# Performance work log

Hardware: AMD Instinct MI355X
Metric: run time of the kernel (lower is better)

Reference implementation:

```python
"""Hybrid streaming-encoder trunk: DEPTH layers, each with parallel head groups (Hymba style).

Every layer computes
  h = h + RMSNorm_post(W_o [DiffAttn | GLA | MultiPool](RMSNorm_pre(h) W_in))
  h = h + RMSNorm_post(W_down( GeGLU( causal_dwconv3( RMSNorm_pre(h) W_up ))))
All token mixers are chunk-causal with CHUNK = 64 frames.

Inputs:  x (BATCH, SEQ, D_MODEL) float32 plus per-layer stacked parameters.
Output:  (BATCH, SEQ, D_MODEL).
"""
import math
import jax, jax.numpy as jnp
from jax import lax
import numpy as np

D_MODEL = 4096
BATCH = 2
SEQ = 4096
DEPTH = 2

CHUNK = 64
Q_BLOCK = 128
EPS = 1e-6
A_HEADS = 8
A_DH = 128
A_WIDTH = A_HEADS * 2 * A_DH
B_HEADS = 4
B_DK = 128
B_DV = 256
B_WIDTH = B_HEADS * B_DV
GATE_RANK = 16
GATE_TAU = 16.0
POOL_WINDOWS = (2, 4, 8, 16)
N_POOL = len(POOL_WINDOWS)
POOL_CH = 256
C_WIDTH = N_POOL * POOL_CH
MIX_WIDTH = A_WIDTH + B_WIDTH + C_WIDTH
IN_SIZES = (A_WIDTH, A_WIDTH, A_WIDTH,
            B_HEADS * B_DK, B_HEADS * B_DK,
            B_WIDTH, B_WIDTH,
            GATE_RANK,
            C_WIDTH)
IN_COLS = int(sum(IN_SIZES))
IN_SPLITS = [int(s) for s in np.cumsum(IN_SIZES)[:-1]]
D_FF = 11008
CONV_K = 3


def rmsnorm(x, g):
    xf = x.astype(jnp.float32)
    y = xf * lax.rsqrt(jnp.mean(xf * xf, axis=-1, keepdims=True) + EPS)
    return (y * g.astype(jnp.float32)).astype(x.dtype)


def alibi_slopes(n_heads):
    return 2.0 ** (-8.0 * jnp.arange(1, n_heads + 1, dtype=jnp.float32) / n_heads)


def diff_attention(q, k, v, lam):
    """q, k: (B,S,H,2,DH); v: (B,S,H,2*DH); lam scalar. Block-causal chunk mask + ALiBi."""
    B, S, H = q.shape[0], q.shape[1], q.shape[2]
    E = v.shape[-1]
    scale = 1.0 / math.sqrt(A_DH)
    slopes = alibi_slopes(H)
    kpos = jnp.arange(S)
    kchunk = kpos // CHUNK
    k1, k2 = k[..., 0, :], k[..., 1, :]

    def block(i):
        start = i * Q_BLOCK
        qb = lax.dynamic_slice_in_dim(q, start, Q_BLOCK, axis=1)
        qpos = start + jnp.arange(Q_BLOCK)
        allowed = kchunk[None, :] <= (qpos // CHUNK)[:, None]
        dist = jnp.abs(qpos[:, None] - kpos[None, :]).astype(jnp.float32)
        bias = jnp.where(allowed[None], -slopes[:, None, None] * dist[None], -jnp.inf)

        def probs(qh, kh):
            s = jnp.einsum('bqhd,bkhd->bhqk', qh, kh).astype(jnp.float32) * scale + bias
            return jax.nn.softmax(s, axis=-1)

        attn = probs(qb[..., 0, :], k1) - lam * probs(qb[..., 1, :], k2)
        return jnp.einsum('bhqk,bkhe->bqhe', attn.astype(v.dtype), v)

    out = lax.map(block, jnp.arange(S // Q_BLOCK))
    return out.transpose(1, 0, 2, 3, 4).reshape(B, S, H, E)


def gla(q, k, v, log_a):
    """Chunked gated linear attention. q,k,log_a: (B,S,H,DK); v: (B,S,H,DV). Causal per frame."""
    dtype = v.dtype
    B, S, H, DK = q.shape
    DV = v.shape[-1]
    nc = S // CHUNK

    def to_chunks(t):
        return t.astype(jnp.float32).reshape(B, nc, CHUNK, H, t.shape[-1]).transpose(1, 0, 3, 2, 4)

    causal = jnp.tril(jnp.ones((CHUNK, CHUNK), dtype=bool))

    def step(state, inp):
        qc, kc, vc, gc = inp
        b = jnp.cumsum(gc, axis=2)
        diff = b[:, :, :, None, :] - b[:, :, None, :, :]
        decay = jnp.exp(jnp.where(causal[None, None, :, :, None], diff, -jnp.inf))
        a = jnp.einsum('bhtd,bhsd,bhtsd->bhts', qc, kc, decay)
        o = jnp.einsum('bhts,bhse->bhte', a, vc) + jnp.einsum('bhtd,bhde->bhte', qc * jnp.exp(b), state)
        b_last = b[:, :, -1:, :]
        new_state = jnp.exp(b_last[:, :, 0, :])[..., None] * state + \
            jnp.einsum('bhsd,bhse->bhde', kc * jnp.exp(b_last - b), vc)
        return new_state, o

    init = jnp.zeros((B, H, DK, DV), jnp.float32)
    _, o = lax.scan(step, init, (to_chunks(q), to_chunks(k), to_chunks(v), to_chunks(log_a)))
    return o.transpose(1, 0, 3, 2, 4).reshape(B, S, H, DV).astype(dtype)


def pool_mixer(u, w_pool, scale):
    """u (B,S,C_WIDTH): per group trailing mean over window w minus the token, group linear, channel scale."""
    B, S, _ = u.shape
    uf = u.astype(jnp.float32).reshape(B, S, N_POOL, POOL_CH)
    cs = jnp.concatenate([jnp.zeros((B, 1, N_POOL, POOL_CH), jnp.float32),
                          jnp.cumsum(uf, axis=1)], axis=1)
    hi = jnp.arange(1, S + 1)
    outs = []
    for g, w in enumerate(POOL_WINDOWS):
        lo = jnp.maximum(hi - w, 0)
        cnt = (hi - lo).astype(jnp.float32)
        win_sum = cs[:, 1:, g, :] - jnp.take(cs[:, :, g, :], lo, axis=1)
        outs.append(win_sum / cnt[None, :, None] - uf[:, :, g, :])
    d = jnp.stack(outs, axis=2).astype(u.dtype)
    y = jnp.einsum('bsgc,gcd->bsgd', d, w_pool).reshape(B, S, C_WIDTH)
    return y * scale


def causal_dwconv(z, w, b):
    """z (B,S,C), w (CONV_K,C), b (C): left-padded depthwise conv over positions."""
    S = z.shape[1]
    zp = jnp.pad(z, ((0, 0), (CONV_K - 1, 0), (0, 0)))
    y = b
    for t in range(CONV_K):
        y = y + zp[:, t:t + S] * w[t]
    return y


def setup_inputs(seed: int = 0) -> dict:
    key = jax.random.key(seed)
    ks = jax.random.split(key, 24)
    f32 = jnp.float32
    nrm = lambda k, shape, s: jax.random.normal(k, shape, f32) * s
    gain = lambda k, shape: 1.0 + 0.02 * jax.random.normal(k, shape, f32)
    L = DEPTH
    return {
        "x": nrm(ks[0], (BATCH, SEQ, D_MODEL), 1.0),
        "w_in": nrm(ks[1], (L, D_MODEL, IN_COLS), D_MODEL ** -0.5),
        "w_gate_lr2": nrm(ks[2], (L, GATE_RANK, B_HEADS * B_DK), GATE_RANK ** -0.5),
        "b_gate": nrm(ks[3], (L, B_HEADS * B_DK), 0.1),
        "lam_q1": nrm(ks[4], (L, A_DH), 0.1),
        "lam_k1": nrm(ks[5], (L, A_DH), 0.1),
        "lam_q2": nrm(ks[6], (L, A_DH), 0.1),
        "lam_k2": nrm(ks[7], (L, A_DH), 0.1),
        "g_subln": gain(ks[8], (L, 2 * A_DH)),
        "g_gla": gain(ks[9], (L, B_WIDTH)),
        "w_pool": nrm(ks[10], (L, N_POOL, POOL_CH, POOL_CH), POOL_CH ** -0.5),
        "pool_scale": gain(ks[11], (L, C_WIDTH)),
        "w_o": nrm(ks[12], (L, MIX_WIDTH, D_MODEL), MIX_WIDTH ** -0.5),
        "w_up": nrm(ks[13], (L, D_MODEL, 2 * D_FF), D_MODEL ** -0.5),
        "w_conv": nrm(ks[14], (L, CONV_K, 2 * D_FF), CONV_K ** -0.5),
        "b_conv": nrm(ks[15], (L, 2 * D_FF), 0.01),
        "w_down": nrm(ks[16], (L, D_FF, D_MODEL), D_FF ** -0.5),
        "g_pre_mix": gain(ks[17], (L, D_MODEL)),
        "g_post_mix": gain(ks[18], (L, D_MODEL)),
        "g_pre_ffn": gain(ks[19], (L, D_MODEL)),
        "g_post_ffn": gain(ks[20], (L, D_MODEL)),
    }


def reference(x, w_in, w_gate_lr2, b_gate, lam_q1, lam_k1, lam_q2, lam_k2, g_subln, g_gla,
              w_pool, pool_scale, w_o, w_up, w_conv, b_conv, w_down,
              g_pre_mix, g_post_mix, g_pre_ffn, g_post_ffn):
    B, S, _ = x.shape
    h = x
    for l in range(DEPTH):
        hn = rmsnorm(h, g_pre_mix[l])
        u = hn @ w_in[l]
        qa, ka, va, qb, kb, vb, gb, zlr, uc = jnp.split(u, IN_SPLITS, axis=-1)

        lam_init = 0.8 - 0.6 * math.exp(-0.3 * l)
        lam = (jnp.exp(jnp.sum(lam_q1[l].astype(jnp.float32) * lam_k1[l].astype(jnp.float32)))
               - jnp.exp(jnp.sum(lam_q2[l].astype(jnp.float32) * lam_k2[l].astype(jnp.float32)))
               + lam_init)
        oa = diff_attention(qa.reshape(B, S, A_HEADS, 2, A_DH),
                            ka.reshape(B, S, A_HEADS, 2, A_DH),
                            va.reshape(B, S, A_HEADS, 2 * A_DH), lam)
        oa = (rmsnorm(oa, g_subln[l]) * (1.0 - lam_init)).reshape(B, S, A_WIDTH)

        log_a = jax.nn.log_sigmoid(
            (zlr @ w_gate_lr2[l] + b_gate[l]).astype(jnp.float32)) / GATE_TAU
        ob = gla(qb.reshape(B, S, B_HEADS, B_DK) * (B_DK ** -0.5),
                 kb.reshape(B, S, B_HEADS, B_DK),
                 vb.reshape(B, S, B_HEADS, B_DV),
                 log_a.reshape(B, S, B_HEADS, B_DK))
        ob = rmsnorm(ob, g_gla[l].reshape(B_HEADS, B_DV)).reshape(B, S, B_WIDTH) * jax.nn.silu(gb)

        oc = pool_mixer(uc, w_pool[l], pool_scale[l])

        mix = jnp.concatenate([oa, ob, oc], axis=-1) @ w_o[l]
        h = h + rmsnorm(mix, g_post_mix[l])

        hn = rmsnorm(h, g_pre_ffn[l])
        z = causal_dwconv(hn @ w_up[l], w_conv[l], b_conv[l])
        gate, val = jnp.split(z, 2, axis=-1)
        f = (jax.nn.gelu(gate, approximate=True) * val) @ w_down[l]
        h = h + rmsnorm(f, g_post_ffn[l])
    return h
```

## Files before the change

### kernel.hip

```cpp
#ifndef MK_ONE_LAUNCH
#define MK_ONE_LAUNCH 1
#endif
#ifndef MK_DOUBLE_PHASE
#define MK_DOUBLE_PHASE (-1)
#endif
#include <hip/hip_runtime.h>
#include <stdint.h>
#include <stdio.h>

typedef unsigned short bf16_t;
typedef short bf16x8 __attribute__((ext_vector_type(8)));
typedef float f32x4 __attribute__((ext_vector_type(4)));
typedef float f32x16 __attribute__((ext_vector_type(16)));

constexpr int D = 4096, SEQ = 4096, M = 8192, DEPTH = 2;
constexpr int NIN = 10256, DFF = 11008, NUP = 22016;
constexpr int UNW = 7168, UTW = 3072;
constexpr float EPS = 1e-6f;
constexpr int UN_QA = 0, UN_KA = 2048, UN_QB = 4096, UN_KB = 4608, UN_GB = 5120, UN_UC = 6144;
constexpr int SRC_QA = 0, SRC_KA = 2048, SRC_VA = 4096, SRC_QB = 6144, SRC_KB = 6656, SRC_VB = 7168, SRC_GB = 8192, SRC_ZLR = 9216, SRC_UC = 9232;

constexpr size_t MiB = 1u << 20;
constexpr size_t WS_CTL = 0;
constexpr size_t WS_W0 = 1 * MiB;
// ... 180 lines not shown
    for (int d = 0; d < 128; ++d) S[d] = 0.f;
    for (int t = 0; t < SEQ; ++t) {
        const size_t tok = (size_t)b * SEQ + t;
        if (e < 128) {
            float x = bg[h * 128 + e];
#pragma unroll
            for (int r = 0; r < 16; ++r) x += ZLR[tok * 16 + r] * w2[r * 512 + h * 128 + e];
            const float ls = fminf(x, 0.f) - log1pf(expf(-fabsf(x)));
            sa[e] = expf(ls * (1.f / 16.f));
            sk[e] = bf2f(UN[tok * UNW + UN_KB + h * 128 + e]);
            sq[e] = bf2f(UN[tok * UNW + UN_QB + h * 128 + e]) * 0.08838834764831845f;
        }
        __syncthreads();
        const float v = bf2f(UT[(size_t)(2048 + h * 256 + e) * M + tok]);
        float o = 0.f;
#pragma unroll
        for (int d = 0; d < 128; ++d) { S[d] = sa[d] * S[d] + sk[d] * v; o += sq[d] * S[d]; }
        const float ws = wave_sum(o * o);
        if ((e & 63) == 0) red[e >> 6] = ws;
        __syncthreads();
        const float ms = (red[0] + red[1] + red[2] + red[3]) * (1.f / 256.f);
        const float g = bf2f(UN[tok * UNW + UN_GB + h * 256 + e]);
        const float out = o * rsqrtf(ms + EPS) * ggla[h * 256 + e] * (g / (1.f + expf(-g)));
        MIX[tok * D + 2048 + h * 256 + e] = f2bf(out);
    }
}

__global__ void k_pool_d(const bf16_t* UN, bf16_t* DP) {
    const int idx = blockIdx.x * 256 + threadIdx.x, c = idx & 1023, tok = idx >> 10, t = tok & (SEQ - 1), g = c >> 8, w = 2 << g;
    const int lo = (t + 1 - w) > 0 ? (t + 1 - w) : 0;
    float s = 0.f;
    for (int j = lo; j <= t; ++j) s += bf2f(UN[(size_t)(tok - t + j) * UNW + UN_UC + c]);
    DP[(size_t)tok * 1024 + c] = f2bf(s / (float)(t + 1 - lo) - bf2f(UN[(size_t)tok * UNW + UN_UC + c]));
}

__device__ __forceinline__ float gelu_tanh(float x) { const float u = 0.7978845608028654f * (x + 0.044715f * x * x * x); return 0.5f * x * (1.f + tanhf(u)); }
__global__ void k_convglu(const bf16_t* Z, const float* wc, const float* bc, bf16_t* F) {
    const size_t idx = (size_t)blockIdx.x * 256 + threadIdx.x; const int c = (int)(idx % DFF); const size_t tok = idx / DFF; const int t = (int)(tok & (SEQ - 1));
    float gte = bc[c], val = bc[c + DFF];
#pragma unroll
    for (int j = 0; j < 3; ++j) { const int tt = t - 2 + j; if (tt >= 0) { const size_t r = (tok - 2 + j) * (size_t)NUP;
        gte += wc[j * NUP + c] * bf2f(Z[r + c]); val += wc[j * NUP + c + DFF] * bf2f(Z[r + c + DFF]); } }
    F[tok * DFF + c] = f2bf(gelu_tanh(gte) * val);
}


#define LAS __attribute__((address_space(3)))
#define GAS __attribute__((address_space(1)))
typedef unsigned u32x4 __attribute__((ext_vector_type(4)));
typedef unsigned u32x2 __attribute__((ext_vector_type(2)));
typedef float f32x2 __attribute__((ext_vector_type(2)));
typedef GAS unsigned gu32;
#define RLX_AGENT __ATOMIC_RELAXED, __HIP_MEMORY_SCOPE_AGENT
constexpr size_t OFF_WZ = 370 * MiB + 512 * 1024;
constexpr int RING_BYTES = 141312, LDSCTL_OFF = RING_BYTES, MISC_OFF = LDSCTL_OFF + 320, LDS_BYTES = 147456;
constexpr int CW_BAR = 4096, CW_KMAX = 8192, CW_QUEUE = 12288;
constexpr size_t CTL_ZERO_BYTES = 64 * 1024;

__device__ __forceinline__ unsigned cvt_pk_bf16(float lo, float hi) { unsigned r; asm volatile("v_cvt_pk_bf16_f32 %0, %1, %2" : "=v"(r) : "v"(lo), "v"(hi)); return r; }

#define XB_TMO      128
#define XB_XCNT(j)  (256  + 64 * (j))
#define XB_XSUB(j)  (1280 + 64 * (j))
#define XB_XGEN(j)  (2304 + 64 * (j))
#define XB_TOP      3328
#define XB_TOPGEN   3392
#define XCD_BAR_WORDS 3456
#define XB_SPIN_CAP (1u << 18)
__device__ __forceinline__ unsigned xb_ld(unsigned* p)              { return __hip_atomic_load(p, __ATOMIC_RELAXED, __HIP_MEMORY_SCOPE_AGENT); }
__device__ __forceinline__ unsigned xb_add(unsigned* p, unsigned v) { return __hip_atomic_fetch_add(p, v, __ATOMIC_RELAXED, __HIP_MEMORY_SCOPE_AGENT); }
__device__ __forceinline__ unsigned xb_xcc_id() { return (unsigned)__builtin_amdgcn_s_getreg((3 << 11) | 20) & 0xFu; }
#define XB_SPIN(cond, bar) do { unsigned _sp = 0; while (cond) { __builtin_amdgcn_s_sleep(1); \
    if ((++_sp & 255u) == 0u) { if (xb_ld(&(bar)[XB_TMO])) break; if (_sp > XB_SPIN_CAP) { atomicAdd(&(bar)[XB_TMO], 1u); break; } } } } while (0)
struct XcdBarrier { unsigned* bar; unsigned x; volatile LAS unsigned* st; };
__device__ __forceinline__ XcdBarrier xcd_barrier_post(unsigned* bar, volatile LAS unsigned* st) {
    XcdBarrier b; b.bar = bar; b.x = xb_xcc_id(); b.st = st;
    if (threadIdx.x == 0) (void)xb_add(&bar[XB_XCNT(b.x)], 1u);
    return b;
}
__device__ __forceinline__ void xcd_barrier_complete(unsigned* bar, unsigned x, unsigned& nloc, unsigned& nx) {
    const unsigned G = gridDim.x * gridDim.y * gridDim.z;
    unsigned sum, cnt, mine, sp = 0u;
    for (;;) {
        sum = 0u; cnt = 0u; mine = 0u;
#pragma unroll
        for (unsigned j = 0; j < 16; ++j) { const unsigned c = xb_ld(&bar[XB_XCNT(j)]); sum += c; cnt += (c > 0u) ? 1u : 0u; mine = (j == x) ? c : mine; }
        if (sum == G) break;
        __builtin_amdgcn_s_sleep(1);
        if ((++sp & 255u) == 0u) { if (xb_ld(&bar[XB_TMO])) break; if (sp > XB_SPIN_CAP) { atomicAdd(&bar[XB_TMO], 1u); break; } }
    }
    nloc = mine > 0u ? mine : 1u; nx = cnt > 0u ? cnt : 1u;
}
__device__ __forceinline__ void xcd_barrier(const XcdBarrier& b) {
    asm volatile("s_waitcnt vmcnt(0)" ::: "memory");
    __syncthreads();
    if (threadIdx.x == 0) {
        unsigned* bar = b.bar;
        __builtin_amdgcn_s_waitcnt(0);
        unsigned nloc = b.st[0], nx = b.st[1];
        if (nloc == 0u) { xcd_barrier_complete(bar, b.x, nloc, nx); b.st[0] = nloc; b.st[1] = nx; }
        const unsigned old = xb_add(&bar[XB_XSUB(b.x)], 1u);
        const unsigned gen = old / nloc;
        if (old + 1u == (gen + 1u) * nloc) {
            __builtin_amdgcn_fence(__ATOMIC_RELEASE, "agent");
            asm volatile("s_waitcnt vmcnt(0)" ::: "memory");
            const unsigned og = xb_add(&bar[XB_TOP], 1u);
// ... 17 lines not shown
__host__ __device__ __forceinline__ int lds_byte(int r, int c) { const int st = (r >> 4) * 2 + (c >> 5), rr = r & 15, cc = c & 31, ob = rr * 64 + cc * 2; return st * 1024 + (ob ^ (((ob >> 9) & 1) << 5)); }
__host__ __device__ __forceinline__ void stage_rc(int b, int& R, int& C) { const int st = b / 1024, sb = b % 1024, swz = sb ^ (((sb >> 9) & 1) << 5); R = (st >> 1) * 16 + swz / 64; C = (st & 1) * 32 + (swz % 64) / 2; }
__host__ __device__ __forceinline__ int perm32(int rho) { const int n = rho >> 4, i = rho & 15; return 8 * (i >> 2) + 4 * n + (i & 3); }

struct Unit { int pm, pn, kind; };
struct Gemm { const bf16_t* A[2]; const bf16_t* Bt[2]; int lda, ldb, K; };

__device__ __forceinline__ void tile_of(int wgid, int nM, int nN, int& pm, int& pn) {
    const int nwg = nM * nN; { const int q = nwg / NXCD, r = nwg % NXCD, xcd = wgid % NXCD, off = wgid / NXCD; wgid = (xcd < r ? xcd * (q + 1) : r * (q + 1) + (xcd - r) * q) + off; }
    const int nig = WGM * nN, gid = wgid / nig, fm = gid * WGM, gsz = (nM - fm) < WGM ? (nM - fm) : WGM;
    pm = fm + ((wgid % nig) % gsz); pn = (wgid % nig) / gsz;
}
struct Order2 {
    int nM0, nN0, nM1, nN1, G, c;
    __device__ __forceinline__ bool next(int i, Unit& u) const {
        const int L = i * G + c, n0 = nM0 * nN0;
        if (L < n0) { u.kind = 0; tile_of(L, nM0, nN0, u.pm, u.pn); return true; }
        if (L < n0 + nM1 * nN1) { u.kind = 1; tile_of(L - n0, nM1, nN1, u.pm, u.pn); return true; }
        return false;
    }
    __device__ __forceinline__ void a_ready(const Unit&) const {}
    __device__ __forceinline__ void done(const Unit&) const {}
};

struct EpiBf16 {
    static constexpr bool PERM = true;
    bf16_t* O[2]; int ldc[2];
    __device__ __forceinline__ void operator()(const f32x4 (&acc)[2][2][4][2], const Unit& u, int wr, int wc, int fr, int fq) const {
        const int row0 = u.pm * BM + wr * 64 + fr, col0 = u.pn * BM + wc * 32 + 8 * fq;
        bf16_t* base = u.kind ? O[1] : O[0]; const int ld = u.kind ? ldc[1] : ldc[0];
#pragma unroll
        for (int ai = 0; ai < 2; ++ai)
#pragma unroll
            for (int m = 0; m < 4; ++m) { bf16_t* rowp = base + (size_t)(row0 + ai * HALF + m * 16) * ld + col0;
#pragma unroll
                for (int bj = 0; bj < 2; ++bj) { const f32x4 v0 = acc[ai][bj][m][0], v1 = acc[ai][bj][m][1];
                    u32x4 w; w.x = cvt_pk_bf16(v0[0], v0[1]); w.y = cvt_pk_bf16(v0[2], v0[3]); w.z = cvt_pk_bf16(v1[0], v1[1]); w.w = cvt_pk_bf16(v1[2], v1[3]);
                    *(u32x4*)(rowp + bj * HALF) = w; } }
    }
};
struct EpiF32 {
    static constexpr bool PERM = false;
    float* C; int ldc;
    __device__ __forceinline__ void operator()(const f32x4 (&acc)[2][2][4][2], const Unit& u, int wr, int wc, int fr, int fq) const {
        const int row0 = u.pm * BM + wr * 64 + fr, col0 = u.pn * BM + wc * 32 + 4 * fq;
#pragma unroll
        for (int ai = 0; ai < 2; ++ai)
#pragma unroll
            for (int m = 0; m < 4; ++m) { float* rowp = C + (size_t)(row0 + ai * HALF + m * 16) * ldc + col0;
#pragma unroll
                for (int bj = 0; bj < 2; ++bj)
#pragma unroll
                    for (int n = 0; n < 2; ++n) *(f32x4*)(rowp + bj * HALF + n * 16) = acc[ai][bj][m][n]; }
    }
};

template <class Epi, class Sched, bool ALIGN_EPI, bool SP2>
__device__ __forceinline__ void gemm_phase(LAS unsigned char* lds, const Gemm g, const Sched& S, const Epi& E) {
    int tid = threadIdx.x; asm volatile("" : "+v"(tid));
    const int wid = __builtin_amdgcn_readfirstlane(tid >> 6), lane = tid & 63, wr = wid >> 2, wc = wid & 3, fr = lane & 15, fq = lane >> 4;
    const int K = g.K, nt = K / BK;
    unsigned voffA[2], voffB[2];
#pragma unroll
    for (int i = 0; i < 2; ++i) { int R, C; stage_rc(tid * 16 + i * 8192, R, C); const int Rb = Epi::PERM ? ((R & ~31) + perm32(R & 31)) : R;
        voffA[i] = (unsigned)(R * g.lda + C) * 2u; voffB[i] = (unsigned)(Rb * g.ldb + C) * 2u; }
    const size_t kstep = (size_t)(BK * 2);
    const size_t hstepA = (size_t)HALF * g.lda * 2, hstepB = (size_t)HALF * g.ldb * 2;
    const size_t tstepA = 2 * hstepA, tstepB = 2 * hstepB;
    const unsigned ldsw = (unsigned)wid * 1024u;
    const int aoff = lds_byte(wr * 64 + fr, fq * 8), boff = lds_byte(wc * 32 + fr, fq * 8);
#define PG8_SA(b, h) (((b) * 2 + (h)) * HTB)
#define PG8_SB(b, h) ((4 + (b) * 2 + (h)) * HTB)
#define PG8_STAGE(bufoff, gbase, voff) do { _Pragma("unroll") for (int _i = 0; _i < 2; ++_i) \
        __builtin_amdgcn_global_load_lds((const unsigned*)((const char*)(gbase) + (voff)[_i]), (LAS unsigned*)(lds + (bufoff) + ldsw + _i * 8192), 16, 0, 0); } while (0)
#define PG8_LDA(dst, b, h) do { _Pragma("unroll") for (int m = 0; m < 4; ++m) _Pragma("unroll") for (int k = 0; k < 2; ++k) dst[m][k] = *(const LAS bf16x8*)(lds + PG8_SA(b, h) + aoff + m * 2048 + k * 1024); } while (0)
#define PG8_LDB(dst, b, h) do { _Pragma("unroll") for (int n = 0; n < 2; ++n) _Pragma("unroll") for (int k = 0; k < 2; ++k) dst[n][k] = *(const LAS bf16x8*)(lds + PG8_SB(b, h) + boff + n * 2048 + k * 1024); } while (0)
#define PG8_MMA(ai, bj, At, Bt) do { __builtin_amdgcn_s_setprio(1); _Pragma("unroll") for (int m = 0; m < 4; ++m) _Pragma("unroll") for (int n = 0; n < 2; ++n) _Pragma("unroll") for (int k = 0; k < 2; ++k) \
        acc[ai][bj][m][n] = __builtin_amdgcn_mfma_f32_16x16x32_bf16(Bt[n][k], At[m][k], acc[ai][bj][m][n], 0, 0, 0); __builtin_amdgcn_s_setprio(0); } while (0)
#define PG8_WAIT_V(n) asm volatile("s_waitcnt vmcnt(" #n ")" ::: "memory")
#define PG8_WAIT_L(n) asm volatile("s_waitcnt lgkmcnt(" #n ")" ::: "memory")
#define PG8_BAR __builtin_amdgcn_s_barrier()
#define PG8_SCHED __builtin_amdgcn_sched_barrier(0)
    Unit cur, nxt; int ui = 0;
    if (!S.next(0, cur)) return;
    f32x4 acc[2][2][4][2];
#pragma unroll
    for (int a = 0; a < 2; ++a)
#pragma unroll
        for (int b = 0; b < 2; ++b)
#pragma unroll
            for (int m = 0; m < 4; ++m)
#pragma unroll
                for (int n = 0; n < 2; ++n) acc[a][b][m][n] = (f32x4){0.f, 0.f, 0.f, 0.f};
    bf16x8 At[4][2], B0[2][2], B1[2][2];
    const char* cA = (const char*)(cur.kind ? g.A[1] : g.A[0]) + (size_t)cur.pm * tstepA; const char* cB = (const char*)(cur.kind ? g.Bt[1] : g.Bt[0]) + (size_t)cur.pn * tstepB;
    S.a_ready(cur);
    if constexpr (SP2) {
        PG8_STAGE(PG8_SB(0, 0), cB, voffB); PG8_STAGE(PG8_SB(0, 1), cB + hstepB, voffB); PG8_STAGE(PG8_SA(0, 0), cA, voffA); PG8_STAGE(PG8_SA(0, 1), cA + hstepA, voffA);
        if (wr == 1) PG8_BAR;
        PG8_WAIT_V(2); PG8_BAR;
        PG8_STAGE(PG8_SB(1, 0), cB + kstep, voffB); PG8_STAGE(PG8_SA(1, 0), cA + kstep, voffA); PG8_STAGE(PG8_SB(1, 1), cB + hstepB + kstep, voffB);
        PG8_WAIT_V(6); PG8_BAR;
    } else {
        PG8_STAGE(PG8_SB(0, 0), cB, voffB); PG8_STAGE(PG8_SA(0, 0), cA, voffA); PG8_STAGE(PG8_SB(0, 1), cB + hstepB, voffB); PG8_STAGE(PG8_SA(0, 1), cA + hstepA, voffA);
        if (wr == 1) PG8_BAR;
        PG8_WAIT_V(4); PG8_BAR;
// ... 401 lines not shown
    f32x4 hv[16];
    const f32x4* src = (const f32x4*)((X ? X : H) + (size_t)row * D) + lane;
#pragma unroll
    for (int j = 0; j < 16; ++j) hv[j] = src[64 * j];
    if (Y) {
        const u32x2* yp = (const u32x2*)(Y + (size_t)row * D) + lane;
        f32x4 yv[16]; float s = 0.f;
#pragma unroll
        for (int j = 0; j < 16; ++j) { const u32x2 w = yp[64 * j]; yv[j] = (f32x4){__uint_as_float(w.x << 16), __uint_as_float(w.x & 0xffff0000u), __uint_as_float(w.y << 16), __uint_as_float(w.y & 0xffff0000u)}; s += yv[j].x * yv[j].x + yv[j].y * yv[j].y + yv[j].z * yv[j].z + yv[j].w * yv[j].w; }
        const float rs = rsqrtf(wave_sum(s) * (1.f / D) + EPS);
#pragma unroll
        for (int j = 0; j < 16; ++j) { const f32x4 g = ((const f32x4*)gpost)[lane + 64 * j]; hv[j] += yv[j] * rs * g; }
    }
    if (X || Y) {
        f32x4* hp = (f32x4*)(H + (size_t)row * D) + lane;
#pragma unroll
        for (int j = 0; j < 16; ++j) hp[64 * j] = hv[j];
    }
    if (gnext) {
        float s = 0.f;
#pragma unroll
        for (int j = 0; j < 16; ++j) s += hv[j].x * hv[j].x + hv[j].y * hv[j].y + hv[j].z * hv[j].z + hv[j].w * hv[j].w;
        const float rs = rsqrtf(wave_sum(s) * (1.f / D) + EPS);
        u32x2* op = (u32x2*)(HN + (size_t)row * D) + lane;
#pragma unroll
        for (int j = 0; j < 16; ++j) { const f32x4 g = ((const f32x4*)gnext)[lane + 64 * j]; const f32x4 v = hv[j] * rs * g;
            u32x2 o; o.x = cvt_pk_bf16(v.x, v.y); o.y = cvt_pk_bf16(v.z, v.w); op[64 * j] = o; }
    }
}

__device__ __forceinline__ void zlr_rows(const bf16_t* HN, const bf16_t* WZ, float* ZLR, int rb, LAS unsigned char* lds, int tid, int wave, int lane) {
    const int r = lane & 31, h = lane >> 5;
    f32x16 acc;
#pragma unroll
    for (int e = 0; e < 16; ++e) acc[e] = 0.f;
    const bf16_t* ap = HN + (size_t)(rb * 32 + r) * D + wave * 512 + 8 * h;
    const bf16_t* bp = WZ + (size_t)r * D + wave * 512 + 8 * h;
#pragma unroll 8
    for (int k = 0; k < 512; k += 16) acc = __builtin_amdgcn_mfma_f32_32x32x16_bf16(*(const bf16x8*)(ap + k), *(const bf16x8*)(bp + k), acc, 0, 0, 0);
    LAS float* red = (LAS float*)lds;
    if (r < 16) {
#pragma unroll
        for (int e = 0; e < 16; ++e) red[(wave * 32 + (e & 3) + 8 * (e >> 2) + 4 * h) * 16 + r] = acc[e];
    }
    __syncthreads();
    { const int row = tid >> 4, n = tid & 15; float s = 0.f;
#pragma unroll
      for (int w = 0; w < 8; ++w) s += red[(w * 32 + row) * 16 + n];
      ZLR[(size_t)(rb * 32 + row) * 16 + n] = s; }
    __syncthreads();
}


__device__ __forceinline__ void knorm_rows(const bf16_t* UN, unsigned* KMAX, int rb, LAS unsigned char* lds, int tid) {
    const int row = tid >> 4, hm = tid & 15; const size_t tok = (size_t)rb * 32 + row;
    const bf16_t* kp = UN + tok * UNW + UN_KA + hm * 128; float s = 0.f;
#pragma unroll
    for (int c = 0; c < 16; ++c) { const bf16x8 v = *(const bf16x8*)(kp + 8 * c);
#pragma unroll
        for (int e = 0; e < 8; ++e) { const float x = bf2f((bf16_t)v[e]); s += x * x; } }
    LAS float* red = (LAS float*)lds;
    red[hm * 33 + row] = sqrtf(s);
    __syncthreads();
    if (tid < 16) { float m = 0.f;
#pragma unroll
        for (int r2 = 0; r2 < 32; ++r2) m = fmaxf(m, red[tid * 33 + r2]);
        const int b = (int)(((size_t)rb * 32) >> 12), tile = (int)((((size_t)rb * 32) & (SEQ - 1)) >> 6);
        __hip_atomic_fetch_max(KMAX + (b * 16 + tid) * 64 + tile, __float_as_uint(m), __ATOMIC_RELAXED, __HIP_MEMORY_SCOPE_AGENT); }
    __syncthreads();
}
__device__ __forceinline__ float gelu_tanh_fast(float x) { const float u = 1.5957691216057308f * (x + 0.044715f * x * x * x); return x / (1.f + __expf(-u)); }
__device__ __forceinline__ void conv_run(const bf16_t* Z, const float* wc, const float* bc, bf16_t* F, int run, int tid) {
    const size_t t0 = (size_t)run * 32; const bool first = ((run * 32) & (SEQ - 1)) == 0;
    for (int oc = tid; oc < DFF / 8; oc += 512) {
        const int c0 = oc * 8;
        float wg[3][8], wv[3][8], bg[8], bv[8];
#pragma unroll
        for (int j = 0; j < 3; ++j)
#pragma unroll
            for (int q = 0; q < 2; ++q) { const f32x4 a = *(const f32x4*)(wc + (size_t)j * NUP + c0 + 4 * q), b = *(const f32x4*)(wc + (size_t)j * NUP + DFF + c0 + 4 * q);
#pragma unroll
                for (int e = 0; e < 4; ++e) { wg[j][4 * q + e] = a[e]; wv[j][4 * q + e] = b[e]; } }
#pragma unroll
        for (int q = 0; q < 2; ++q) { const f32x4 a = *(const f32x4*)(bc + c0 + 4 * q), b = *(const f32x4*)(bc + DFF + c0 + 4 * q);
#pragma unroll
            for (int e = 0; e < 4; ++e) { bg[4 * q + e] = a[e]; bv[4 * q + e] = b[e]; } }
        float g2[8], g1[8], v2[8], v1[8];
        if (first) {
#pragma unroll
            for (int e = 0; e < 8; ++e) { g2[e] = 0.f; g1[e] = 0.f; v2[e] = 0.f; v1[e] = 0.f; }
        } else {
            const bf16x8 a2 = *(const bf16x8*)(Z + (t0 - 2) * NUP + c0), a1 = *(const bf16x8*)(Z + (t0 - 1) * NUP + c0), b2 = *(const bf16x8*)(Z + (t0 - 2) * NUP + DFF + c0), b1 = *(const bf16x8*)(Z + (t0 - 1) * NUP + DFF + c0);
#pragma unroll
            for (int e = 0; e < 8; ++e) { g2[e] = bf2f((bf16_t)a2[e]); g1[e] = bf2f((bf16_t)a1[e]); v2[e] = bf2f((bf16_t)b2[e]); v1[e] = bf2f((bf16_t)b1[e]); }
        }
#pragma unroll 4
        for (int r = 0; r < 32; ++r) {
            const bf16x8 a0 = *(const bf16x8*)(Z + (t0 + r) * NUP + c0), b0 = *(const bf16x8*)(Z + (t0 + r) * NUP + DFF + c0);
            float o[8];
#pragma unroll
            for (int e = 0; e < 8; ++e) { const float g0 = bf2f((bf16_t)a0[e]), v0 = bf2f((bf16_t)b0[e]);
                const float gt = bg[e] + wg[0][e] * g2[e] + wg[1][e] * g1[e] + wg[2][e] * g0, vl = bv[e] + wv[0][e] * v2[e] + wv[1][e] * v1[e] + wv[2][e] * v0;
                o[e] = gelu_tanh_fast(gt) * vl; g2[e] = g1[e]; g1[e] = g0; v2[e] = v1[e]; v1[e] = v0; }
            u32x4 w; w.x = cvt_pk_bf16(o[0], o[1]); w.y = cvt_pk_bf16(o[2], o[3]); w.z = cvt_pk_bf16(o[4], o[5]); w.w = cvt_pk_bf16(o[6], o[7]);
            *(u32x4*)(F + (t0 + r) * DFF + c0) = w;
        }
    }
}

constexpr int NPH = 21;
struct Args { const float* in[21]; float* out; unsigned char* ws; int ph_lo, ph_hi; };

__device__ __forceinline__ const void* lds_ptr(volatile LAS unsigned* A, int i) {
    const unsigned lo = __builtin_amdgcn_readfirstlane(A[2 * i]), hi = __builtin_amdgcn_readfirstlane(A[2 * i + 1]);
    return (const void*)(const GAS void*)(((unsigned long long)hi << 32) | (unsigned long long)lo);
}
constexpr int ARGS_OFF = RING_BYTES + 1024;
template <int LO, int HI> __global__ void __launch_bounds__(512, 2) fwd(Args args) {
    extern __shared__ __attribute__((aligned(16))) unsigned char lds_raw[];
    LAS unsigned char* lds = (LAS unsigned char*)lds_raw;
    volatile LAS unsigned* MISC = (volatile LAS unsigned*)(lds + MISC_OFF);
    volatile LAS unsigned* AP = (volatile LAS unsigned*)(lds + ARGS_OFF);
    const int wave = __builtin_amdgcn_readfirstlane((int)threadIdx.x >> 6);
#define FRESH_TID() int tid = threadIdx.x; asm volatile("" : "+v"(tid)); const int lane = tid & 63
#define P(i) ((const float*)lds_ptr(AP, (i)))
#define WSP() ((unsigned char*)lds_ptr(AP, 22))
    const int G = gridDim.x; const int bx = blockIdx.x; const int vcu = (G % 8 == 0) ? (bx % 8) * (G / 8) + bx / 8 : bx;
    constexpr int lo = LO, hi = HI;
    for (int u = threadIdx.x; u < (LDS_BYTES - LDSCTL_OFF) / 4; u += 512) ((LAS unsigned*)(lds + LDSCTL_OFF))[u] = 0u;
    __syncthreads();
    if (threadIdx.x == 0) {
        volatile LAS unsigned long long* A8 = (volatile LAS unsigned long long*)(lds + ARGS_OFF);
#pragma unroll
        for (int i = 0; i < 21; ++i) A8[i] = (unsigned long long)args.in[i];
        A8[21] = (unsigned long long)args.out; A8[22] = (unsigned long long)args.ws;
    }
    __syncthreads();
    XcdBarrier bar; bar.bar = (unsigned*)(WSP() + WS_CTL) + CW_BAR; bar.x = 0; bar.st = nullptr;
    if (hi - lo > 1) bar = xcd_barrier_post((unsigned*)(WSP() + WS_CTL) + CW_BAR, MISC + 8);
#define IN(k) (lo <= (k) && (k) < hi)
#define BOTH(k) (IN(k) && IN((k) + 1))
#define GRID_BAR(k) do { if (BOTH(k)) xcd_barrier(bar); } while (0)
#define REP(k) _Pragma("unroll") for (int rep_ = 0; rep_ < ((k) == MK_DOUBLE_PHASE ? 2 : 1); ++rep_)
    const int gw = vcu * 8 + wave, NGW = G * 8;

    if (IN(0)) REP(0) {
        FRESH_TID();
        unsigned char* ws = WSP();
        LAS float* scr = (LAS float*)(lds + wave * 16384);
        for (int it = gw; it < 2 * I_LAYER; it += NGW) {
            const int l = it >= I_LAYER ? 1 : 0; int r = it - l * I_LAYER;
            unsigned char* wl = ws + WS_W0 + (size_t)l * W_LAYER;
            if (r < I_IN) { const int kb = r / 320, nb = r % 320, d0 = nb * 32; cvt_item(P(1) + (size_t)l * D * NIN, NIN, win_src_col(d0), 32, (bf16_t*)(wl + OFF_WN), D, d0, kb * 64, scr, lane); continue; } r -= I_IN;
            if (r < I_Z) { cvt_item(P(1) + (size_t)l * D * NIN, NIN, SRC_ZLR, 16, (bf16_t*)(wl + OFF_WZ), D, 0, r * 64, scr, lane); continue; } r -= I_Z;
            if (r < I_O) { const int kb = r / 128, nb = r % 128; cvt_item(P(12) + (size_t)l * D * D, D, nb * 32, 32, (bf16_t*)(wl + OFF_WO), D, nb * 32, kb * 64, scr, lane); continue; } r -= I_O;
            if (r < I_UP) { const int kb = r / 688, nb = r % 688; cvt_item(P(13) + (size_t)l * D * NUP, NUP, nb * 32, 32, (bf16_t*)(wl + OFF_WUP), D, nb * 32, kb * 64, scr, lane); continue; } r -= I_UP;
            if (r < I_DN) { const int kb = r / 128, nb = r % 128; cvt_item(P(16) + (size_t)l * DFF * D, D, nb * 32, 32, (bf16_t*)(wl + OFF_WDN), DFF, nb * 32, kb * 64, scr, lane); continue; } r -= I_DN;
            { const int g = r >> 5, kb = (r >> 3) & 3, nb = r & 7; cvt_item(P(10) + ((size_t)l * 4 + g) * 65536, 256, nb * 32, 32, (bf16_t*)(wl + OFF_WP) + (size_t)g * 65536, 256, nb * 32, kb * 64, scr, lane); }
        }
        { const float* x = P(0); float* H = (float*)P(21); const float* g0 = P(17); bf16_t* HN = (bf16_t*)(ws + WS_HN);
          for (int m = gw; m < M; m += NGW) norm_row(x, H, nullptr, nullptr, g0, HN, m, lane); }
        GRID_BAR(0);
    }

    _Pragma("unroll") for (int l = 0; l < DEPTH; ++l) {
        const int pb = 1 + 10 * l;
        if (IN(pb + 0)) REP(pb + 0) {
            unsigned char* ws = WSP(); unsigned char* wl = ws + WS_W0 + (size_t)l * W_LAYER;
            const bf16_t* HN = (const bf16_t*)(ws + WS_HN);
            { pg8::Gemm g; g.A[0] = HN; g.Bt[0] = (const bf16_t*)(wl + OFF_WN); g.A[1] = (const bf16_t*)(wl + OFF_WT); g.Bt[1] = HN; g.lda = D; g.ldb = D; g.K = D;
              pg8::Order2 S; S.nM0 = M / 256; S.nN0 = UNW / 256; S.nM1 = UTW / 256; S.nN1 = M / 256; S.G = G; S.c = bx;
              pg8::EpiBf16 E; E.O[0] = (bf16_t*)(ws + WS_UN); E.ldc[0] = UNW; E.O[1] = (bf16_t*)(ws + WS_UT); E.ldc[1] = M;
              pg8::gemm_phase<pg8::EpiBf16, pg8::Order2, PG8_ALIGN, PG8_SP2>(lds, g, S, E); }
            FRESH_TID();
            for (int rb = bx; rb < M / 32; rb += G) zlr_rows(HN, (const bf16_t*)(wl + OFF_WZ), (float*)(ws + WS_ZLR), rb, lds, tid, wave, lane);
            for (int rb = bx; rb < M / 32; rb += G) knorm_rows((const bf16_t*)(ws + WS_UN), (unsigned*)(ws + WS_CTL) + CW_KMAX + l * 2048, rb, lds, tid);
            GRID_BAR(pb + 0);
        }
        if (IN(pb + 1)) REP(pb + 1) {
            FRESH_TID();
            unsigned char* ws = WSP(); unsigned char* gs = ws + WS_GLA;
            const bf16_t* UN = (const bf16_t*)(ws + WS_UN); const bf16_t* UT = (const bf16_t*)(ws + WS_UT); bf16_t* MIX = (bf16_t*)(ws + WS_MIX);
            { const float* w2 = P(2) + (size_t)l * 16 * 512; const float* bgt = P(3) + (size_t)l * 512; const float* ZLR = (const float*)(ws + WS_ZLR);
              FRESH_TID();
              for (int u = vcu; u < 512; u += G) gla::g1_unit(lds, UN, UT, ZLR, w2, bgt, gs, u, tid, wave, lane); }
            { const bf16_t* WP = (const bf16_t*)(ws + WS_W0 + (size_t)l * W_LAYER + OFF_WP); const float* psc = P(11) + (size_t)l * 1024;
              FRESH_TID();
              for (int pu = vcu; pu < 256; pu += G) pool_unit(lds, UN, WP, psc, MIX, pu, tid, wave, lane); }
            { const float lam_init = 0.8f - 0.6f * expf(-0.3f * (float)l);
              float lam = lam_of(P(4) + l * 128, P(5) + l * 128, P(6) + l * 128, P(7) + l * 128, lane, lam_init);
              lam = __uint_as_float(__builtin_amdgcn_readfirstlane(__float_as_uint(lam)));
              const float* gsub = P(8) + l * 256;
              FRESH_TID();
              unsigned* ctl = (unsigned*)(ws + WS_CTL);
              for (;;) {
                  if (tid == 0) MISC[16] = __hip_atomic_fetch_add(ctl + CW_QUEUE + l * 64, 1u, __ATOMIC_RELAXED, __HIP_MEMORY_SCOPE_AGENT);
                  __syncthreads();
                  const int idx = __builtin_amdgcn_readfirstlane((int)MISC[16]);
                  __syncthreads();
                  if (idx >= 512) break;
                  att::unit(lds, UN, UT, MIX, ctl + CW_KMAX + l * 2048, idx & 1, 7 - ((idx >> 1) & 7), 31 - (idx >> 4), lam, gsub, 1.f - lam_init, wave, lane); } }
            GRID_BAR(pb + 1);
        }
        if (IN(pb + 2)) REP(pb + 2) {
            FRESH_TID();
            unsigned char* gs = WSP() + WS_GLA;
            for (int p = vcu * 512 + tid; p < 131072; p += G * 512) gla::g2_scan(gs, p);
            GRID_BAR(pb + 2);
        }
        if (IN(pb + 3)) REP(pb + 3) {
            FRESH_TID();
            unsigned char* ws = WSP(); unsigned char* gs = ws + WS_GLA; const float* gg = P(9) + (size_t)l * 1024;
            for (int u = vcu; u < 512; u += G) gla::g3_unit(lds, (const bf16_t*)(ws + WS_UN), gs, gg, (bf16_t*)(ws + WS_MIX), u, tid, wave, lane);
            GRID_BAR(pb + 3);
        }
        if (IN(pb + 4)) REP(pb + 4) {
            unsigned char* ws = WSP(); unsigned char* wl = ws + WS_W0 + (size_t)l * W_LAYER;
            pg8::Gemm g; g.A[0] = (const bf16_t*)(ws + WS_MIX); g.Bt[0] = (const bf16_t*)(wl + OFF_WO); g.A[1] = g.A[0]; g.Bt[1] = g.Bt[0]; g.lda = D; g.ldb = D; g.K = D;
            pg8::Order2 S; S.nM0 = M / 256; S.nN0 = D / 256; S.nM1 = 0; S.nN1 = 1; S.G = G; S.c = bx;
            pg8::EpiBf16 E; E.O[0] = (bf16_t*)(ws + WS_Y); E.ldc[0] = D; E.O[1] = E.O[0]; E.ldc[1] = D;
            pg8::gemm_phase<pg8::EpiBf16, pg8::Order2, PG8_ALIGN, PG8_SP2>(lds, g, S, E);
            GRID_BAR(pb + 4);
        }
        if (IN(pb + 5)) {
            FRESH_TID();
            unsigned char* ws = WSP(); float* H = (float*)P(21); const bf16_t* Y = (const bf16_t*)(ws + WS_Y); const float* gp = P(18) + (size_t)l * D; const float* gn = P(19) + (size_t)l * D; bf16_t* HN = (bf16_t*)(ws + WS_HN);
            for (int m = gw; m < M; m += NGW) norm_row(nullptr, H, Y, gp, gn, HN, m, lane);
            GRID_BAR(pb + 5);
        }
        if (IN(pb + 6)) REP(pb + 6) {
            unsigned char* ws = WSP(); unsigned char* wl = ws + WS_W0 + (size_t)l * W_LAYER;
            pg8::Gemm g; g.A[0] = (const bf16_t*)(ws + WS_HN); g.Bt[0] = (const bf16_t*)(wl + OFF_WUP); g.A[1] = g.A[0]; g.Bt[1] = g.Bt[0]; g.lda = D; g.ldb = D; g.K = D;
            pg8::Order2 S; S.nM0 = M / 256; S.nN0 = NUP / 256; S.nM1 = 0; S.nN1 = 1; S.G = G; S.c = bx;
            pg8::EpiBf16 E; E.O[0] = (bf16_t*)(ws + WS_Z); E.ldc[0] = NUP; E.O[1] = E.O[0]; E.ldc[1] = NUP;
            pg8::gemm_phase<pg8::EpiBf16, pg8::Order2, PG8_ALIGN, PG8_SP2>(lds, g, S, E);
            GRID_BAR(pb + 6);
        }
        if (IN(pb + 7)) REP(pb + 7) {
            FRESH_TID();
            unsigned char* ws = WSP(); const float* wc = P(14) + (size_t)l * 3 * NUP; const float* bc = P(15) + (size_t)l * NUP;
            for (int run = bx; run < M / 32; run += G) conv_run((const bf16_t*)(ws + WS_Z), wc, bc, (bf16_t*)(ws + WS_F), run, tid);
            GRID_BAR(pb + 7);
        }
        if (IN(pb + 8)) REP(pb + 8) {
            unsigned char* ws = WSP(); unsigned char* wl = ws + WS_W0 + (size_t)l * W_LAYER;
            pg8::Gemm g; g.A[0] = (const bf16_t*)(ws + WS_F); g.Bt[0] = (const bf16_t*)(wl + OFF_WDN); g.A[1] = g.A[0]; g.Bt[1] = g.Bt[0]; g.lda = DFF; g.ldb = DFF; g.K = DFF;
            pg8::Order2 S; S.nM0 = M / 256; S.nN0 = D / 256; S.nM1 = 0; S.nN1 = 1; S.G = G; S.c = bx;
            pg8::EpiBf16 E; E.O[0] = (bf16_t*)(ws + WS_Y); E.ldc[0] = D; E.O[1] = E.O[0]; E.ldc[1] = D;
            pg8::gemm_phase<pg8::EpiBf16, pg8::Order2, PG8_ALIGN, PG8_SP2>(lds, g, S, E);
            GRID_BAR(pb + 8);
        }
        if (IN(pb + 9)) {
            FRESH_TID();
            unsigned char* ws = WSP(); float* H = (float*)P(21); const bf16_t* Y = (const bf16_t*)(ws + WS_Y); const float* gp = P(20) + (size_t)l * D; const float* gn = l + 1 < DEPTH ? P(17) + (size_t)(l + 1) * D : nullptr; bf16_t* HN = (bf16_t*)(ws + WS_HN);
            for (int m = gw; m < M; m += NGW) norm_row(nullptr, H, Y, gp, gn, HN, m, lane);
            GRID_BAR(pb + 9);
        }
    }
#undef IN
#undef BOTH
#undef GRID_BAR
}

static int g_grid = 0;
template <int LO, int HI> static void launch_range(hipStream_t stream, const Args& a) {
    static bool attr = false;
    if (!attr) { if (hipFuncSetAttribute((const void*)fwd<LO, HI>, hipFuncAttributeMaxDynamicSharedMemorySize, LDS_BYTES) != hipSuccess) fprintf(stderr, "kernel_launch: hipFuncSetAttribute failed\n"); attr = true; }
    hipLaunchKernelGGL((fwd<LO, HI>), dim3(g_grid), dim3(512), LDS_BYTES, stream, a);
    const hipError_t le = hipPeekAtLastError();
    if (le != hipSuccess) fprintf(stderr, "kernel_launch: fwd launch [%d,%d) failed: %s\n", LO, HI, hipGetErrorName(le));
}
template <int P> static void launch_each(hipStream_t stream, const Args& a) { if constexpr (P < NPH) { launch_range<P, P + 1>(stream, a); launch_each<P + 1>(stream, a); } }
extern "C" void kernel_launch(void* const* d_in, const int* in_sizes, int n_in, void* d_out, int out_size, void* d_ws, size_t ws_size, hipStream_t stream) {
    if (n_in != 21 || ws_size < WS_END) { fprintf(stderr, "kernel_launch: unexpected n_in %d or ws %zu < %zu\n", n_in, ws_size, (size_t)WS_END); return; }
    if (g_grid == 0) {
        int dev = 0, cus = 0;
        if (hipGetDevice(&dev) != hipSuccess || hipDeviceGetAttribute(&cus, hipDeviceAttributeMultiprocessorCount, dev) != hipSuccess) { fprintf(stderr, "kernel_launch: device query failed\n"); g_grid = -1; return; }
        g_grid = cus;
    }
    if (g_grid < 0) return;
    (void)hipMemsetAsync((char*)d_ws + WS_CTL, 0, CTL_ZERO_BYTES, stream);
    Args a{};
    for (int i = 0; i < 21; ++i) a.in[i] = (const float*)d_in[i];
    a.out = (float*)d_out; a.ws = (unsigned char*)d_ws;
#if MK_ONE_LAUNCH
    launch_range<0, NPH>(stream, a);
#else
    launch_each<0>(stream, a);
#endif
}
```

Measured before the change: 6.837 ms.

## Fuse causal depthwise conv and GeGLU into the up-projection GEMM epilogue

The up-projection GEMM epilogue now computes the causal 3-tap conv and GeGLU in registers and writes bf16 F directly, so the Z intermediate is never stored. Gate and value columns are interleaved by permuting W_up rows at weight conversion time. Neighbour rows come from DPP lane rotation, with boundary rows exchanged through LDS inside a tile and saved to an fp32 side buffer across tiles. A small fix-up phase then recomputes only the tile-boundary rows. This removes a full write and read of the large Z tensor, at the cost of a heavier epilogue and an extra barrier inside it.

Result: faster. 6.627 ms (-3.1%).

```diff
diff --git a/kernel.hip b/kernel.hip
--- a/kernel.hip
+++ b/kernel.hip
@@ -256,6 +256,7 @@
 typedef float f32x2 __attribute__((ext_vector_type(2)));
 typedef GAS unsigned gu32;
 #define RLX_AGENT __ATOMIC_RELAXED, __HIP_MEMORY_SCOPE_AGENT
+constexpr size_t WS_ZB = WS_DP;
 constexpr size_t OFF_WZ = 370 * MiB + 512 * 1024;
 constexpr int RING_BYTES = 141312, LDSCTL_OFF = RING_BYTES, MISC_OFF = LDSCTL_OFF + 320, LDS_BYTES = 147456;
 constexpr int CW_BAR = 4096, CW_KMAX = 8192, CW_QUEUE = 12288;
@@ -379,6 +380,64 @@
                 for (int bj = 0; bj < 2; ++bj)
 #pragma unroll
                     for (int n = 0; n < 2; ++n) *(f32x4*)(rowp + bj * HALF + n * 16) = acc[ai][bj][m][n]; }
+    }
+};
+
+
+__device__ __forceinline__ float dpp_ror1(float x) { return __int_as_float(__builtin_amdgcn_update_dpp(0, __float_as_int(x), 0x121, 0xf, 0xf, false)); }
+__device__ __forceinline__ float dpp_ror2(float x) { return __int_as_float(__builtin_amdgcn_update_dpp(0, __float_as_int(x), 0x122, 0xf, 0xf, false)); }
+__device__ __forceinline__ float gelu_tanh_e(float x) { const float u = 1.5957691216057308f * (x + 0.044715f * x * x * x); return x * __builtin_amdgcn_rcpf(1.f + __expf(-u)); }
+struct EpiConvGlu {
+    static constexpr bool PERM = true;
+    bf16_t* F; float* ZB; const float* wcv; const float* bcv; LAS unsigned char* halo;
+    __device__ __forceinline__ void operator()(const f32x4 (&acc)[2][2][4][2], const Unit& u, int wr, int wc, int fr, int fq) const {
+        const int colt = wc * 32 + 8 * fq, ch = u.pn * 128 + colt;
+        LAS float* HL = (LAS float*)halo;
+        if (fr >= 14) {
+#pragma unroll
+            for (int ai = 0; ai < 2; ++ai) { const int blk = 2 * ai + wr;
+#pragma unroll
+                for (int bj = 0; bj < 2; ++bj)
+#pragma unroll
+                    for (int n = 0; n < 2; ++n) { const f32x4 v = acc[ai][bj][3][n];
+                        if (blk < 3) *(LAS f32x4*)(HL + ((blk + 1) * 2 + (fr - 14)) * 256 + bj * 128 + colt + 4 * n) = v;
+                        else *(f32x4*)(ZB + ((size_t)u.pm * 4 + 2 + (fr - 14)) * NUP + bj * DFF + ch + 4 * n) = v; } }
+        }
+        if (wr == 0 && fr < 2) {
+#pragma unroll
+            for (int bj = 0; bj < 2; ++bj)
+#pragma unroll
+                for (int n = 0; n < 2; ++n) *(f32x4*)(ZB + ((size_t)u.pm * 4 + fr) * NUP + bj * DFF + ch + 4 * n) = acc[0][bj][0][n];
+        }
+        asm volatile("s_waitcnt lgkmcnt(0)" ::: "memory"); __builtin_amdgcn_s_barrier(); asm volatile("" ::: "memory");
+#pragma unroll
+        for (int n = 0; n < 2; ++n) {
+            float wg[3][4], wv[3][4], bg[4], bv[4];
+#pragma unroll
+            for (int j = 0; j < 3; ++j) { const f32x4 a = *(const f32x4*)(wcv + (size_t)j * NUP + ch + 4 * n), b = *(const f32x4*)(wcv + (size_t)j * NUP + DFF + ch + 4 * n);
+#pragma unroll
+                for (int e = 0; e < 4; ++e) { wg[j][e] = a[e]; wv[j][e] = b[e]; } }
+            { const f32x4 a = *(const f32x4*)(bcv + ch + 4 * n), b = *(const f32x4*)(bcv + DFF + ch + 4 * n);
+#pragma unroll
+              for (int e = 0; e < 4; ++e) { bg[e] = a[e]; bv[e] = b[e]; } }
+#pragma unroll
+            for (int ai = 0; ai < 2; ++ai) { const int blk = 2 * ai + wr;
+                f32x4 pg = (f32x4){0.f, 0.f, 0.f, 0.f}, pv = (f32x4){0.f, 0.f, 0.f, 0.f};
+                if (blk > 0 && fr >= 14) { pg = *(const LAS f32x4*)(HL + (blk * 2 + (fr - 14)) * 256 + colt + 4 * n); pv = *(const LAS f32x4*)(HL + (blk * 2 + (fr - 14)) * 256 + 128 + colt + 4 * n); }
+#pragma unroll
+                for (int m = 0; m < 4; ++m) { float o[4];
+#pragma unroll
+                    for (int j = 0; j < 4; ++j) {
+                        const float g0 = acc[ai][0][m][n][j], v0 = acc[ai][1][m][n][j];
+                        const float g1 = dpp_ror1(fr == 15 ? pg[j] : g0), g2 = dpp_ror2(fr >= 14 ? pg[j] : g0);
+                        const float v1 = dpp_ror1(fr == 15 ? pv[j] : v0), v2 = dpp_ror2(fr >= 14 ? pv[j] : v0);
+                        const float gt = bg[j] + wg[0][j] * g2 + wg[1][j] * g1 + wg[2][j] * g0, vl = bv[j] + wv[0][j] * v2 + wv[1][j] * v1 + wv[2][j] * v0;
+                        o[j] = gelu_tanh_e(gt) * vl; }
+                    u32x2 w; w.x = cvt_pk_bf16(o[0], o[1]); w.y = cvt_pk_bf16(o[2], o[3]);
+                    *(u32x2*)(F + (size_t)(u.pm * BM + ai * HALF + wr * 64 + m * 16 + fr) * DFF + ch + 4 * n) = w;
+                    pg = acc[ai][0][m][n]; pv = acc[ai][1][m][n]; }
+            }
+        }
     }
 };
 
@@ -886,6 +945,16 @@
 }
 
 
+__device__ __forceinline__ void fix_rows(const float* ZB, const float* wc, const float* bc, bf16_t* F, int it) {
+    const int c4 = it % (DFF / 4), rest = it / (DFF / 4), rr = rest & 1, ti = rest >> 1, pm = ti + 1 + ti / 15, c0 = c4 * 4;
+    const float* zb = ZB + (size_t)pm * 4 * NUP; const float* zp = zb - (size_t)4 * NUP;
+    const float* r0 = zb + (size_t)rr * NUP; const float* r1 = rr ? zb : zp + (size_t)3 * NUP; const float* r2 = rr ? zp + (size_t)3 * NUP : zp + (size_t)2 * NUP;
+    const f32x4 g0 = *(const f32x4*)(r0 + c0), g1 = *(const f32x4*)(r1 + c0), g2 = *(const f32x4*)(r2 + c0), v0 = *(const f32x4*)(r0 + DFF + c0), v1 = *(const f32x4*)(r1 + DFF + c0), v2 = *(const f32x4*)(r2 + DFF + c0);
+    const f32x4 wg0 = *(const f32x4*)(wc + c0), wg1 = *(const f32x4*)(wc + NUP + c0), wg2 = *(const f32x4*)(wc + 2 * NUP + c0), wv0 = *(const f32x4*)(wc + DFF + c0), wv1 = *(const f32x4*)(wc + NUP + DFF + c0), wv2 = *(const f32x4*)(wc + 2 * NUP + DFF + c0);
+    const f32x4 gt = *(const f32x4*)(bc + c0) + wg0 * g2 + wg1 * g1 + wg2 * g0, vl = *(const f32x4*)(bc + DFF + c0) + wv0 * v2 + wv1 * v1 + wv2 * v0;
+    u32x2 w; w.x = cvt_pk_bf16(pg8::gelu_tanh_e(gt[0]) * vl[0], pg8::gelu_tanh_e(gt[1]) * vl[1]); w.y = cvt_pk_bf16(pg8::gelu_tanh_e(gt[2]) * vl[2], pg8::gelu_tanh_e(gt[3]) * vl[3]);
+    *(u32x2*)(F + (size_t)(pm * 256 + rr) * DFF + c0) = w;
+}
 __device__ __forceinline__ void knorm_rows(const bf16_t* UN, unsigned* KMAX, int rb, LAS unsigned char* lds, int tid) {
     const int row = tid >> 4, hm = tid & 15; const size_t tok = (size_t)rb * 32 + row;
     const bf16_t* kp = UN + tok * UNW + UN_KA + hm * 128; float s = 0.f;
@@ -988,7 +1057,8 @@
             if (r < I_IN) { const int kb = r / 320, nb = r % 320, d0 = nb * 32; cvt_item(P(1) + (size_t)l * D * NIN, NIN, win_src_col(d0), 32, (bf16_t*)(wl + OFF_WN), D, d0, kb * 64, scr, lane); continue; } r -= I_IN;
             if (r < I_Z) { cvt_item(P(1) + (size_t)l * D * NIN, NIN, SRC_ZLR, 16, (bf16_t*)(wl + OFF_WZ), D, 0, r * 64, scr, lane); continue; } r -= I_Z;
             if (r < I_O) { const int kb = r / 128, nb = r % 128; cvt_item(P(12) + (size_t)l * D * D, D, nb * 32, 32, (bf16_t*)(wl + OFF_WO), D, nb * 32, kb * 64, scr, lane); continue; } r -= I_O;
-            if (r < I_UP) { const int kb = r / 688, nb = r % 688; cvt_item(P(13) + (size_t)l * D * NUP, NUP, nb * 32, 32, (bf16_t*)(wl + OFF_WUP), D, nb * 32, kb * 64, scr, lane); continue; } r -= I_UP;
+            if (r < I_UP) { const int kb = r / 688, nb = r % 688, d0 = nb * 32, src = ((d0 >> 7) & 1) * DFF + 128 * (d0 >> 8) + (d0 & 127);
+                cvt_item(P(13) + (size_t)l * D * NUP, NUP, src, 32, (bf16_t*)(wl + OFF_WUP), D, d0, kb * 64, scr, lane); continue; } r -= I_UP;
             if (r < I_DN) { const int kb = r / 128, nb = r % 128; cvt_item(P(16) + (size_t)l * DFF * D, D, nb * 32, 32, (bf16_t*)(wl + OFF_WDN), DFF, nb * 32, kb * 64, scr, lane); continue; } r -= I_DN;
             { const int g = r >> 5, kb = (r >> 3) & 3, nb = r & 7; cvt_item(P(10) + ((size_t)l * 4 + g) * 65536, 256, nb * 32, 32, (bf16_t*)(wl + OFF_WP) + (size_t)g * 65536, 256, nb * 32, kb * 64, scr, lane); }
         }
@@ -1066,14 +1136,14 @@
             unsigned char* ws = WSP(); unsigned char* wl = ws + WS_W0 + (size_t)l * W_LAYER;
             pg8::Gemm g; g.A[0] = (const bf16_t*)(ws + WS_HN); g.Bt[0] = (const bf16_t*)(wl + OFF_WUP); g.A[1] = g.A[0]; g.Bt[1] = g.Bt[0]; g.lda = D; g.ldb = D; g.K = D;
             pg8::Order2 S; S.nM0 = M / 256; S.nN0 = NUP / 256; S.nM1 = 0; S.nN1 = 1; S.G = G; S.c = bx;
-            pg8::EpiBf16 E; E.O[0] = (bf16_t*)(ws + WS_Z); E.ldc[0] = NUP; E.O[1] = E.O[0]; E.ldc[1] = NUP;
-            pg8::gemm_phase<pg8::EpiBf16, pg8::Order2, PG8_ALIGN, PG8_SP2>(lds, g, S, E);
+            pg8::EpiConvGlu E; E.F = (bf16_t*)(ws + WS_F); E.ZB = (float*)(ws + WS_ZB); E.wcv = P(14) + (size_t)l * 3 * NUP; E.bcv = P(15) + (size_t)l * NUP; E.halo = lds + 131072;
+            pg8::gemm_phase<pg8::EpiConvGlu, pg8::Order2, PG8_ALIGN, PG8_SP2>(lds, g, S, E);
             GRID_BAR(pb + 6);
         }
         if (IN(pb + 7)) REP(pb + 7) {
             FRESH_TID();
             unsigned char* ws = WSP(); const float* wc = P(14) + (size_t)l * 3 * NUP; const float* bc = P(15) + (size_t)l * NUP;
-            for (int run = bx; run < M / 32; run += G) conv_run((const bf16_t*)(ws + WS_Z), wc, bc, (bf16_t*)(ws + WS_F), run, tid);
+            for (int it = vcu * 512 + tid; it < 30 * 2 * (DFF / 4); it += G * 512) fix_rows((const float*)(ws + WS_ZB), wc, bc, (bf16_t*)(ws + WS_F), it);
             GRID_BAR(pb + 7);
         }
         if (IN(pb + 8)) REP(pb + 8) {
```
